# Performance work log

Hardware: AMD Instinct MI355X
Metric: run time of the kernel (lower is better)

## Reference

```python
"""Two-layer hybrid decoder trunk (causal), all SEQ positions at once.

Layer 0 (even): RMSNorm -> ONE combined input projection whose columns are
partitioned between two parallel head groups:
  A: chunked gMLP spatial gating (16 channel groups, causal 128x128 position
     mixing inside each 128-position chunk), widened by a SiLU gate path,
  B: Mamba-2 SSD (32 heads x 64, 4 B/C groups, state 128, causal depthwise
     conv on x/B/C, chunked scan, SiLU-gated grouped RMSNorm),
  branch outputs concatenated -> ONE output projection -> residual add.
Layer 1 (odd): RMSNorm -> one projection to q1/q2, k1/k2, v and a SiLU gate ->
  differential attention (16 heads, ALiBi on both softmax maps, learned lambda,
  per-head RMSNorm * (1 - lambda_init)) -> gate -> output projection -> residual.
Final RMSNorm.

Input x: (BATCH, SEQ, D_MODEL) float32. Output: (BATCH, SEQ, D_MODEL).
"""
import math
import jax, jax.numpy as jnp
from jax import lax

D_MODEL = 2048
BATCH = 8
SEQ = 2048
DEPTH = 2

CHUNK = 128
NORM_EPS = 1e-5

GMLP_WIDTH = D_MODEL
GMLP_GROUPS = 16
GMLP_GROUP_DIM = GMLP_WIDTH // GMLP_GROUPS
SSD_WIDTH = D_MODEL
SSD_HEAD_DIM = 64
SSD_HEADS = SSD_WIDTH // SSD_HEAD_DIM
SSD_GROUPS = 4
SSD_STATE = 128
SSD_CONV = 4
SSD_BC_DIM = SSD_GROUPS * SSD_STATE
SSD_CONV_DIM = SSD_WIDTH + 2 * SSD_BC_DIM
EVEN_MIX = GMLP_WIDTH + SSD_WIDTH
EVEN_SPLITS = (2 * GMLP_WIDTH,
               3 * GMLP_WIDTH,
               3 * GMLP_WIDTH + SSD_WIDTH,
               3 * GMLP_WIDTH + SSD_WIDTH + SSD_CONV_DIM)
EVEN_IN = EVEN_SPLITS[-1] + SSD_HEADS

DIFF_HEADS = 16
DIFF_HEAD_DIM = 64
DIFF_V_DIM = 2 * DIFF_HEAD_DIM
DIFF_WIDTH = DIFF_HEADS * DIFF_V_DIM
ODD_IN = 4 * DIFF_WIDTH


def rms_norm(x, g):
    xf = x.astype(jnp.float32)
    y = xf * lax.rsqrt(jnp.mean(xf * xf, axis=-1, keepdims=True) + NORM_EPS)
    return (y * g.astype(jnp.float32)).astype(x.dtype)


def layer_norm(x, g, b):
    xf = x.astype(jnp.float32)
    mu = jnp.mean(xf, axis=-1, keepdims=True)
    var = jnp.mean(jnp.square(xf - mu), axis=-1, keepdims=True)
    y = (xf - mu) * lax.rsqrt(var + NORM_EPS)
    return (y * g.astype(jnp.float32) + b.astype(jnp.float32)).astype(x.dtype)


def gated_group_rms_norm(y, z, g, n_groups):
    yz = y.astype(jnp.float32) * jax.nn.silu(z.astype(jnp.float32))
    shp = yz.shape
    yz = yz.reshape(shp[:-1] + (n_groups, shp[-1] // n_groups))
    yz = yz * lax.rsqrt(jnp.mean(yz * yz, axis=-1, keepdims=True) + NORM_EPS)
    return (yz.reshape(shp) * g.astype(jnp.float32)).astype(z.dtype)


def causal_depthwise_conv(x, w, bias):
    k = w.shape[0]
    out = lax.conv_general_dilated(
        x, w[:, None, :].astype(x.dtype), window_strides=(1,),
        padding=((k - 1, 0),), dimension_numbers=('NWC', 'WIO', 'NWC'),
        feature_group_count=x.shape[-1])
    return out + bias.astype(x.dtype)


def ssd_chunked_scan(x, dt, a, bmat, cmat):
    """Mamba-2 SSD. x: (b,L,H,P); dt: (b,L,H) f32; a: (H,) f32 (negative);
    bmat, cmat: (b,L,G,N). Head h uses group h // (H // G). Returns (b,L,H,P) f32."""
    b, L, H, P = x.shape
    G, N = bmat.shape[2], bmat.shape[3]
    R = H // G
    nc = L // CHUNK
    xdt = (x.astype(jnp.float32) * dt[..., None]).reshape(b, nc, CHUNK, G, R, P)
    adt = (dt * a).reshape(b, nc, CHUNK, G, R)
    a_cum = jnp.cumsum(adt, axis=2)
    bm = bmat.astype(jnp.float32).reshape(b, nc, CHUNK, G, N)
    cm = cmat.astype(jnp.float32).reshape(b, nc, CHUNK, G, N)
    causal = jnp.tril(jnp.ones((CHUNK, CHUNK), dtype=bool))
    seg = a_cum[:, :, :, None] - a_cum[:, :, None, :]
    decay = jnp.exp(jnp.where(causal[None, None, :, :, None, None], seg, -jnp.inf))
    cb = jnp.einsum('bclgn,bcsgn->bclsg', cm, bm)
    y_diag = jnp.einsum('bclsg,bclsgr,bcsgrp->bclgrp', cb, decay, xdt)
    decay_to_end = jnp.exp(a_cum[:, :, -1:] - a_cum)
    states = jnp.einsum('bclgn,bclgr,bclgrp->bcgrpn', bm, decay_to_end, xdt)
    chunk_decay = jnp.exp(a_cum[:, :, -1])

    def step(carry, inp):
        st, dec = inp
        return carry * dec[..., None, None] + st, carry

    init = jnp.zeros((b, G, R, P, N), jnp.float32)
    _, prev = lax.scan(step, init, (jnp.moveaxis(states, 1, 0), jnp.moveaxis(chunk_decay, 1, 0)))
    prev = jnp.moveaxis(prev, 0, 1)
    y_off = jnp.einsum('bclgn,bcgrpn,bclgr->bclgrp', cm, prev, jnp.exp(a_cum))
    return (y_diag + y_off).reshape(b, L, H, P)


def even_layer(x, norm_g, w_in, gmlp_ln_g, gmlp_ln_b, spatial_w, spatial_b,
               conv_w, conv_b, dt_bias, a_log, d_skip, ssm_norm_g, w_out):
    b, L, _ = x.shape
    h = rms_norm(x, norm_g)
    proj = h @ w_in.astype(h.dtype)
    uv, z_a, z_b, xbc, dt_raw = jnp.split(proj, list(EVEN_SPLITS), axis=-1)

    u, v = jnp.split(jax.nn.gelu(uv), 2, axis=-1)
    v = layer_norm(v, gmlp_ln_g, gmlp_ln_b)
    nc = L // CHUNK
    v = v.reshape(b, nc, CHUNK, GMLP_GROUPS, GMLP_GROUP_DIM)
    causal = jnp.tril(jnp.ones((CHUNK, CHUNK), dtype=bool))
    w_s = jnp.where(causal[None], spatial_w, 0).astype(v.dtype)
    v_mix = jnp.einsum('gts,bnsgc->bntgc', w_s, v) + spatial_b.T.astype(v.dtype)[None, None, :, :, None]
    y_a = u * v_mix.reshape(b, L, GMLP_WIDTH) * jax.nn.silu(z_a)

    xbc = jax.nn.silu(causal_depthwise_conv(xbc, conv_w, conv_b))
    xs, bmat, cmat = jnp.split(xbc, [SSD_WIDTH, SSD_WIDTH + SSD_BC_DIM], axis=-1)
    xs = xs.reshape(b, L, SSD_HEADS, SSD_HEAD_DIM)
    bmat = bmat.reshape(b, L, SSD_GROUPS, SSD_STATE)
    cmat = cmat.reshape(b, L, SSD_GROUPS, SSD_STATE)
    dt = jax.nn.softplus(dt_raw.astype(jnp.float32) + dt_bias.astype(jnp.float32))
    a = -jnp.exp(a_log.astype(jnp.float32))
    y = ssd_chunked_scan(xs, dt, a, bmat, cmat) + d_skip.astype(jnp.float32)[:, None] * xs.astype(jnp.float32)
    y_b = gated_group_rms_norm(y.reshape(b, L, SSD_WIDTH), z_b, ssm_norm_g, SSD_GROUPS)

    y_cat = jnp.concatenate([y_a, y_b.astype(y_a.dtype)], axis=-1)
    return x + (y_cat @ w_out.astype(y_cat.dtype)).astype(x.dtype)


def odd_layer(x, norm_g, w_in, lambda_q1, lambda_k1, lambda_q2, lambda_k2,
              subln_g, w_out, layer_idx):
    b, L, _ = x.shape
    h = rms_norm(x, norm_g)
    proj = h @ w_in.astype(h.dtype)
    q, k, v, gate = jnp.split(proj, 4, axis=-1)
    q = q.reshape(b, L, DIFF_HEADS, 2, DIFF_HEAD_DIM).transpose(0, 2, 3, 1, 4)
    k = k.reshape(b, L, DIFF_HEADS, 2, DIFF_HEAD_DIM).transpose(0, 2, 3, 1, 4)
    v = v.reshape(b, L, DIFF_HEADS, DIFF_V_DIM).transpose(0, 2, 1, 3)

    lambda_init = 0.8 - 0.6 * math.exp(-0.3 * layer_idx)
    lam = (jnp.exp(jnp.sum(lambda_q1.astype(jnp.float32) * lambda_k1.astype(jnp.float32)))
           - jnp.exp(jnp.sum(lambda_q2.astype(jnp.float32) * lambda_k2.astype(jnp.float32)))
           + lambda_init)
    slopes = 2.0 ** (-8.0 * (jnp.arange(DIFF_HEADS, dtype=jnp.float32) + 1.0) / DIFF_HEADS)
    scale = DIFF_HEAD_DIM ** -0.5

    outs = []
    for i in range(L // CHUNK):
        n_k = (i + 1) * CHUNK
        q_blk = q[:, :, :, i * CHUNK:n_k]
        s = jnp.einsum('bhiqd,bhikd->bhiqk', q_blk, k[:, :, :, :n_k]).astype(jnp.float32) * scale
        q_pos = i * CHUNK + jnp.arange(CHUNK)
        dist = (q_pos[:, None] - jnp.arange(n_k)[None, :]).astype(jnp.float32)
        s = s - slopes[:, None, None, None] * dist
        s = jnp.where(dist >= 0, s, -jnp.inf)
        p = jax.nn.softmax(s, axis=-1)
        attn = p[:, :, 0] - lam * p[:, :, 1]
        outs.append(jnp.einsum('bhqk,bhkv->bhqv', attn.astype(v.dtype), v[:, :, :n_k]))
    o = jnp.concatenate(outs, axis=2)
    o = rms_norm(o, subln_g) * (1.0 - lambda_init)
    o = o.transpose(0, 2, 1, 3).reshape(b, L, DIFF_WIDTH) * jax.nn.silu(gate)
    return x + (o @ w_out.astype(o.dtype)).astype(x.dtype)


def setup_inputs(seed: int = 0) -> dict:
    key = jax.random.key(seed)
    ks = jax.random.split(key, 24)
    f32 = jnp.float32
    nrm = lambda k, shp, s: jax.random.normal(k, shp, f32) * s
    x = jax.random.normal(ks[0], (BATCH, SEQ, D_MODEL), f32)
    causal = jnp.tril(jnp.ones((CHUNK, CHUNK), f32))
    dt = jnp.exp(jax.random.uniform(ks[9], (SSD_HEADS,), f32) * (math.log(0.1) - math.log(0.001)) + math.log(0.001))
    return {
        "x": x,
        "l0_norm_g": 1.0 + nrm(ks[1], (D_MODEL,), 0.02),
        "l0_w_in": nrm(ks[2], (D_MODEL, EVEN_IN), D_MODEL ** -0.5),
        "l0_gmlp_ln_g": 1.0 + nrm(ks[3], (GMLP_WIDTH,), 0.02),
        "l0_gmlp_ln_b": nrm(ks[4], (GMLP_WIDTH,), 0.02),
        "l0_spatial_w": nrm(ks[5], (GMLP_GROUPS, CHUNK, CHUNK), 1.0) * causal * lax.rsqrt(jnp.arange(1, CHUNK + 1, dtype=f32))[:, None],
        "l0_spatial_b": 1.0 + nrm(ks[6], (GMLP_GROUPS, CHUNK), 0.1),
        "l0_conv_w": nrm(ks[7], (SSD_CONV, SSD_CONV_DIM), SSD_CONV ** -0.5),
        "l0_conv_b": nrm(ks[8], (SSD_CONV_DIM,), 0.02),
        "l0_dt_bias": dt + jnp.log(-jnp.expm1(-dt)),
        "l0_a_log": jnp.log(jax.random.uniform(ks[10], (SSD_HEADS,), f32, 1.0, 16.0)),
        "l0_d_skip": 1.0 + nrm(ks[11], (SSD_HEADS,), 0.1),
        "l0_ssm_norm_g": 1.0 + nrm(ks[12], (SSD_WIDTH,), 0.02),
        "l0_w_out": nrm(ks[13], (EVEN_MIX, D_MODEL), EVEN_MIX ** -0.5),
        "l1_norm_g": 1.0 + nrm(ks[14], (D_MODEL,), 0.02),
        "l1_w_in": nrm(ks[15], (D_MODEL, ODD_IN), D_MODEL ** -0.5),
        "l1_lambda_q1": nrm(ks[16], (DIFF_HEAD_DIM,), 0.1),
        "l1_lambda_k1": nrm(ks[17], (DIFF_HEAD_DIM,), 0.1),
        "l1_lambda_q2": nrm(ks[18], (DIFF_HEAD_DIM,), 0.1),
        "l1_lambda_k2": nrm(ks[19], (DIFF_HEAD_DIM,), 0.1),
        "l1_subln_g": 1.0 + nrm(ks[20], (DIFF_V_DIM,), 0.02),
        "l1_w_out": nrm(ks[21], (DIFF_WIDTH, D_MODEL), DIFF_WIDTH ** -0.5),
        "final_norm_g": 1.0 + nrm(ks[22], (D_MODEL,), 0.02),
    }


def reference(x, l0_norm_g, l0_w_in, l0_gmlp_ln_g, l0_gmlp_ln_b, l0_spatial_w,
              l0_spatial_b, l0_conv_w, l0_conv_b, l0_dt_bias, l0_a_log, l0_d_skip,
              l0_ssm_norm_g, l0_w_out, l1_norm_g, l1_w_in, l1_lambda_q1,
              l1_lambda_k1, l1_lambda_q2, l1_lambda_k2, l1_subln_g, l1_w_out,
              final_norm_g):
    for layer in range(DEPTH):
        if layer % 2 == 0:
            x = even_layer(x, l0_norm_g, l0_w_in, l0_gmlp_ln_g, l0_gmlp_ln_b,
                           l0_spatial_w, l0_spatial_b, l0_conv_w, l0_conv_b,
                           l0_dt_bias, l0_a_log, l0_d_skip, l0_ssm_norm_g, l0_w_out)
        else:
            x = odd_layer(x, l1_norm_g, l1_w_in, l1_lambda_q1, l1_lambda_k1,
                          l1_lambda_q2, l1_lambda_k2, l1_subln_g, l1_w_out, layer)
    return rms_norm(x, final_norm_g)
```

## Files before the change

kernel.hip:

```cpp
#include <hip/hip_runtime.h>
#include <hip/hip_cooperative_groups.h>
#include <cstdio>
#include <cstdint>
#include <cmath>
namespace cg = cooperative_groups;
namespace pg8 {
#define PG8_LAS __attribute__((address_space(3)))
typedef unsigned short bf16_t;
typedef short bf16x8 __attribute__((ext_vector_type(8)));
typedef float f32x4 __attribute__((ext_vector_type(4)));
typedef unsigned u32x4 __attribute__((ext_vector_type(4)));
constexpr int BM = 256, BK = 64, HALF = 128, HTB = HALF * BK * 2  , STAGE_BYTES = 8 * HTB, NXCD = 8, WGM = 8;

__host__ __device__ __forceinline__ int lds_byte(int r, int c) { const int st = (r >> 4) * 2 + (c >> 5), rr = r & 15, cc = c & 31, ob = rr * 64 + cc * 2; return st * 1024 + (ob ^ (((ob >> 9) & 1) << 5)); }
__host__ __device__ __forceinline__ void stage_rc(int b, int& R, int& C) { const int st = b / 1024, sb = b % 1024, swz = sb ^ (((sb >> 9) & 1) << 5); R = (st >> 1) * 16 + swz / 64; C = (st & 1) * 32 + (swz % 64) / 2; }
__host__ __device__ __forceinline__ int perm32(int rho) { const int n = rho >> 4, i = rho & 15; return 8 * (i >> 2) + 4 * n + (i & 3); }

struct Unit { int pm, pn; };
struct Gemm { const bf16_t* A; const bf16_t* Bt; int M, N, K; };

struct StaticOrder {
    int nM, nN, nwg, G, c;
    __host__ __device__ void init(int M, int N, int G_, int c_) { nM = M / BM; nN = N / BM; nwg = nM * nN; G = G_; c = c_; }
    __host__ __device__ bool next(int i, Unit& u) const {
// ... 69 lines not shown
            const char* a3 = a2 + kstep; const char* b3 = b2 + kstep;
            if (last && has_next) S.a_ready(nxt);
            if constexpr (SP2) {
            PG8_LDB(B0, 0, 0); PG8_LDB(B1, 0, 1); PG8_SCHED; PG8_LDA(At, 0, 0); PG8_STAGE(PG8_SA(1, 1), a1 + hstep, voffA);
            PG8_WAIT_V(8); PG8_WAIT_L(0); PG8_BAR; PG8_MMA(0, 0, At, B0); PG8_MMA(0, 1, At, B1); PG8_BAR; PG8_SCHED;
            PG8_LDA(At, 0, 1); PG8_STAGE(PG8_SB(0, 0), b2, voffB); PG8_STAGE(PG8_SB(0, 1), b2 + hstep, voffB); PG8_STAGE(PG8_SA(0, 0), a2, voffA);
            PG8_WAIT_V(8); PG8_WAIT_L(0); PG8_BAR; PG8_MMA(1, 0, At, B0); PG8_MMA(1, 1, At, B1); PG8_BAR; PG8_SCHED;
            PG8_LDB(B0, 1, 0); PG8_LDB(B1, 1, 1); PG8_SCHED; PG8_LDA(At, 1, 0); PG8_STAGE(PG8_SA(0, 1), a2 + hstep, voffA);
            PG8_WAIT_V(8); PG8_WAIT_L(0); PG8_BAR; PG8_MMA(0, 0, At, B0); PG8_MMA(0, 1, At, B1); PG8_BAR; PG8_SCHED;
            PG8_LDA(At, 1, 1); PG8_STAGE(PG8_SB(1, 0), b3, voffB); PG8_STAGE(PG8_SB(1, 1), b3 + hstep, voffB); PG8_STAGE(PG8_SA(1, 0), a3, voffA);
            PG8_WAIT_V(8); PG8_WAIT_L(0); PG8_BAR; PG8_MMA(1, 0, At, B0); PG8_MMA(1, 1, At, B1); PG8_BAR; PG8_SCHED;
            } else {
            PG8_LDB(B0, 0, 0); PG8_SCHED; PG8_LDA(At, 0, 0); PG8_STAGE(PG8_SA(1, 1), a1 + hstep, voffA);
            PG8_WAIT_L(8); PG8_BAR; PG8_WAIT_L(0); PG8_MMA(0, 0, At, B0); PG8_BAR; PG8_SCHED;
            PG8_LDB(B1, 0, 1); PG8_STAGE(PG8_SB(0, 0), b2, voffB);
            PG8_BAR; PG8_WAIT_L(0); PG8_MMA(0, 1, At, B1); PG8_BAR;
            PG8_LDA(At, 0, 1); PG8_STAGE(PG8_SA(0, 0), a2, voffA);
            PG8_BAR; PG8_WAIT_L(0); PG8_MMA(1, 0, At, B0); PG8_BAR; PG8_SCHED;
            PG8_STAGE(PG8_SB(0, 1), b2 + hstep, voffB);
            PG8_WAIT_V(6); PG8_BAR; PG8_MMA(1, 1, At, B1); PG8_BAR;
            PG8_LDB(B0, 1, 0); PG8_SCHED; PG8_LDA(At, 1, 0); PG8_STAGE(PG8_SA(0, 1), a2 + hstep, voffA);
            PG8_WAIT_L(8); PG8_BAR; PG8_WAIT_L(0); PG8_MMA(0, 0, At, B0); PG8_BAR; PG8_SCHED;
            PG8_LDB(B1, 1, 1); PG8_STAGE(PG8_SB(1, 0), b3, voffB);
            PG8_BAR; PG8_WAIT_L(0); PG8_MMA(0, 1, At, B1); PG8_BAR;
            PG8_LDA(At, 1, 1); PG8_STAGE(PG8_SA(1, 0), a3, voffA);
            PG8_BAR; PG8_WAIT_L(0); PG8_MMA(1, 0, At, B0); PG8_BAR; PG8_SCHED;
            PG8_STAGE(PG8_SB(1, 1), b3 + hstep, voffB);
            PG8_WAIT_V(6); PG8_BAR; PG8_MMA(1, 1, At, B1); PG8_BAR;
            }
        }
        if constexpr (ALIGN_EPI) { if (wr == 0) PG8_BAR; }
        if constexpr (!Epi::AFTER_DRAIN) { E(acc, cur, wr, wc, fr, fq); S.done(cur); }
        if (!has_next) break;
#pragma unroll
        for (int a = 0; a < 2; ++a)
#pragma unroll
            for (int b = 0; b < 2; ++b)
#pragma unroll
                for (int m = 0; m < 4; ++m)
#pragma unroll
                    for (int n = 0; n < 2; ++n) acc[a][b][m][n] = (f32x4){0.f, 0.f, 0.f, 0.f};
        cur = nxt; cA = nA; cB = nB; ++ui;
        if constexpr (ALIGN_EPI) { if (wr == 1) PG8_BAR; }
    }
    PG8_WAIT_V(0);
    if constexpr (!ALIGN_EPI) { if (wr == 0) PG8_BAR; }
    PG8_BAR;
    if constexpr (Epi::AFTER_DRAIN) { E.fused(acc, cur, wr, wc, fr, fq, lds, wid, lane); S.done(cur); }
#undef PG8_SA
#undef PG8_SB
#undef PG8_STAGE
#undef PG8_LDA
#undef PG8_LDB
#undef PG8_MMA
#undef PG8_WAIT_V
#undef PG8_WAIT_L
#undef PG8_BAR
#undef PG8_SCHED
}
}

#define LAS __attribute__((address_space(3)))
typedef unsigned short bf16;
typedef unsigned u32x4 __attribute__((ext_vector_type(4)));
typedef unsigned u32x2 __attribute__((ext_vector_type(2)));
typedef float f32x4 __attribute__((ext_vector_type(4)));
typedef float f32x16 __attribute__((ext_vector_type(16)));
typedef short bf16x8 __attribute__((ext_vector_type(8)));
typedef short v4i16_t __attribute__((ext_vector_type(4)));

constexpr int M = 16384, DM = 2048, SEQ = 2048, NBATCH = 8, NCH = 16;
constexpr int N0P = 11264, N0R = 11296;
constexpr float EPS = 1e-5f;
constexpr float LOG2E = 1.4426950408889634f;
constexpr float QSCALE = 0.125f * LOG2E;
constexpr float LAMBDA_INIT = 0.35550906f;
constexpr size_t MiB = 1u << 20;
constexpr size_t WS_ST0 = 0, WS_ST1 = 128 * 1024, WS_ST2 = 192 * 1024, WS_CD = 256 * 1024, WS_LAM = 300 * 1024;
constexpr size_t WS_DT = 1 * MiB, WS_WSP = 3 * MiB, WS_W0IN = 4 * MiB, WS_W0OUT = 49 * MiB, WS_W1IN = 65 * MiB, WS_W1OUT = 97 * MiB;
constexpr size_t WS_YCAT = 105 * MiB, WS_ZA = 233 * MiB, WS_V = 297 * MiB, WS_H0 = 361 * MiB, WS_XT = 425 * MiB, WS_CN = 489 * MiB, WS_END = 505 * MiB;
constexpr size_t WS_Q = WS_YCAT, WS_K = WS_YCAT + 64 * MiB, WS_X1 = WS_ZA, WS_STATES = WS_V, WS_VT = WS_H0, WS_X1B = WS_H0, WS_O = WS_ZA, WS_VV = WS_XT;
constexpr size_t DO_XBC = 0, DO_BN = 96 * MiB, DO_BT = 112 * MiB, DO_PREV = 0, DO_G = 0;
constexpr int LDS_BYTES = 147456;

__device__ __forceinline__ unsigned pk2(float lo, float hi) {
    typedef float f2 __attribute__((ext_vector_type(2))); typedef __bf16 b2 __attribute__((ext_vector_type(2)));
    f2 v = {lo, hi}; b2 b = __builtin_convertvector(v, b2); return __builtin_bit_cast(unsigned, b);
}
__device__ __forceinline__ float bflo(unsigned u) { return __uint_as_float(u << 16); }
__device__ __forceinline__ float bfhi(unsigned u) { return __uint_as_float(u & 0xffff0000u); }
__device__ __forceinline__ void unpack8(u32x4 r, float* f) { f[0] = bflo(r.x); f[1] = bfhi(r.x); f[2] = bflo(r.y); f[3] = bfhi(r.y); f[4] = bflo(r.z); f[5] = bfhi(r.z); f[6] = bflo(r.w); f[7] = bfhi(r.w); }
__device__ __forceinline__ u32x4 pack8(const float* f) { u32x4 o; o.x = pk2(f[0], f[1]); o.y = pk2(f[2], f[3]); o.z = pk2(f[4], f[5]); o.w = pk2(f[6], f[7]); return o; }
__device__ __forceinline__ float fexp2(float x) { return __builtin_amdgcn_exp2f(x); }
__device__ __forceinline__ float gelu_f(float x) { const float z = 1.5957691216057308f * (x + 0.044715f * x * x * x); return x * __builtin_amdgcn_rcpf(1.0f + __expf(-z)); }
__device__ __forceinline__ float silu_f(float x) { return x * __builtin_amdgcn_rcpf(1.0f + __expf(-x)); }
__device__ __forceinline__ int crow(int r, int h) { return (r & 3) + 8 * (r >> 2) + 4 * h; }
__device__ __forceinline__ f32x16 mfma32(bf16x8 a, bf16x8 b, f32x16 c) { return __builtin_amdgcn_mfma_f32_32x32x16_bf16(a, b, c, 0, 0, 0); }
__device__ __forceinline__ bf16x8 ld_frag16(const bf16* p) { return __builtin_bit_cast(bf16x8, *(const u32x4*)p); }
__device__ __forceinline__ bf16x8 ld_frag8x2(const bf16* p) { const u32x2 lo = *(const u32x2*)p, hi = *(const u32x2*)(p + 8); u32x4 v; v.x = lo.x; v.y = lo.y; v.z = hi.x; v.w = hi.y; return __builtin_bit_cast(bf16x8, v); }
__device__ __forceinline__ bf16x8 pack_frag(const f32x16& x, int s) {
    u32x4 v; v.x = pk2(x[8 * s], x[8 * s + 1]); v.y = pk2(x[8 * s + 2], x[8 * s + 3]); v.z = pk2(x[8 * s + 4], x[8 * s + 5]); v.w = pk2(x[8 * s + 6], x[8 * s + 7]); return __builtin_bit_cast(bf16x8, v);
}
__device__ __forceinline__ float wave_sum(float v) {
#pragma unroll
    for (int o = 1; o < 64; o <<= 1) v += __shfl_xor(v, o);
    return v;
}
#define LDS_WAIT() asm volatile("s_waitcnt lgkmcnt(0)" ::: "memory")
__device__ __forceinline__ void atomic_addf(float* p, float v) { __hip_atomic_fetch_add(p, v, __ATOMIC_RELAXED, __HIP_MEMORY_SCOPE_AGENT); }

struct Params { const float* in[23]; float* out; unsigned char* ws; };
constexpr int PTAB_OFF = LDS_BYTES - 512;
__device__ __forceinline__ unsigned long long ptab_get(int i) {
    const unsigned long long v = ((const LAS unsigned long long*)(PTAB_OFF))[i];
    const unsigned lo = __builtin_amdgcn_readfirstlane((unsigned)v), hi = __builtin_amdgcn_readfirstlane((unsigned)(v >> 32));
    return ((unsigned long long)hi << 32) | lo;
}
struct PT {
    struct InTab { __device__ __forceinline__ const float* operator[](int i) const { return (const float*)(const __attribute__((address_space(1))) float*)ptab_get(i); } } in;
    float* out; unsigned char* ws;
    __device__ __forceinline__ PT() { out = (float*)(__attribute__((address_space(1))) float*)ptab_get(23); ws = (unsigned char*)(__attribute__((address_space(1))) unsigned char*)ptab_get(24); }
};

template <int ACT>
__device__ __forceinline__ void epi_tile_bf16(const f32x4 (&acc)[2][2][4][2], bf16* base, int pitch, int col0, int row0, float sc) {
#pragma unroll
    for (int ai = 0; ai < 2; ++ai)
#pragma unroll
        for (int m = 0; m < 4; ++m) {
            bf16* rowp = base + (size_t)(row0 + ai * 128 + m * 16) * pitch + col0;
#pragma unroll
            for (int bj = 0; bj < 2; ++bj) {
                float v[8];
#pragma unroll
                for (int j = 0; j < 4; ++j) { v[j] = acc[ai][bj][m][0][j]; v[4 + j] = acc[ai][bj][m][1][j]; }
#pragma unroll
                for (int j = 0; j < 8; ++j) { if (ACT == 1) v[j] = gelu_f(v[j]); else if (ACT == 2) v[j] = silu_f(v[j]); else if (ACT == 3) v[j] *= sc; }
                *(u32x4*)(rowp + bj * 128) = pack8(v);
            }
        }
}

struct EpiIn0 {
    static constexpr bool PERM = true, AFTER_DRAIN = false;
    bf16 *ycat, *vbuf, *za, *xbc; float* stats0;
    __device__ __forceinline__ void operator()(const f32x4 (&acc)[2][2][4][2], const pg8::Unit& u, int wr, int wc, int fr, int fq) const {
        const int pn = u.pn, row0 = u.pm * 256 + wr * 64 + fr, cl = wc * 32 + 8 * fq;
        if (pn < 8) { epi_tile_bf16<1>(acc, ycat, 4096, pn * 256 + cl, row0, 1.f); }
        else if (pn < 16) {
#pragma unroll
            for (int ai = 0; ai < 2; ++ai)
#pragma unroll
                for (int m = 0; m < 4; ++m) {
                    const int row = row0 + ai * 128 + m * 16;
                    bf16* rowp = vbuf + (size_t)row * 2048 + (pn - 8) * 256 + cl;
                    float s = 0.f, ss = 0.f;
#pragma unroll
                    for (int bj = 0; bj < 2; ++bj) {
                        float v[8];
#pragma unroll
                        for (int j = 0; j < 4; ++j) { v[j] = gelu_f(acc[ai][bj][m][0][j]); v[4 + j] = gelu_f(acc[ai][bj][m][1][j]); }
#pragma unroll
                        for (int j = 0; j < 8; ++j) { s += v[j]; ss += v[j] * v[j]; }
                        *(u32x4*)(rowp + bj * 128) = pack8(v);
                    }
                    s += __shfl_xor(s, 16); s += __shfl_xor(s, 32); ss += __shfl_xor(ss, 16); ss += __shfl_xor(ss, 32);
// ... 158 lines not shown
                for (int i = 0; i < 8; ++i) c8[i] = o[i][j];
                *(u32x4*)(vT + ((size_t)bc * 2048 + ch0 + j) * 128 + so * 8) = pack8(c8); }
        } else {
            const int sc0 = (k - 16) * 128 + co * 8;
            float cw[4][8], cb[8];
#pragma unroll
            for (int j = 0; j < 8; ++j) { cb[j] = p.in[8][sc0 + j];
#pragma unroll
                for (int kk = 0; kk < 4; ++kk) cw[kk][j] = p.in[7][kk * 3072 + sc0 + j]; }
            const int pos0 = (bc & 15) * 128 + so * 8;
            float xw[11][8];
#pragma unroll
            for (int ii = 0; ii < 11; ++ii) {
                if (pos0 - 3 + ii >= 0) unpack8(*(const u32x4*)(XBC + (size_t)(tok0 - 3 + ii) * 3072 + sc0), xw[ii]);
                else {
#pragma unroll
                    for (int j = 0; j < 8; ++j) xw[ii][j] = 0.f;
                }
            }
#pragma unroll
            for (int i = 0; i < 8; ++i)
#pragma unroll
                for (int j = 0; j < 8; ++j) { float a = cb[j];
#pragma unroll
                    for (int kk = 0; kk < 4; ++kk) a += cw[kk][j] * xw[i + kk][j];
                    o[i][j] = silu_f(a); }
            if (k < 32) {
#pragma unroll
                for (int j = 0; j < 8; ++j) { float c8[8];
#pragma unroll
                    for (int i = 0; i < 8; ++i) c8[i] = o[i][j];
                    *(u32x4*)(xT + ((size_t)bc * 2048 + sc0 + j) * 128 + so * 8) = pack8(c8); }
            } else if (k < 36) {
                const int n0 = sc0 - 2048;
#pragma unroll
                for (int i = 0; i < 8; ++i) *(u32x4*)(Bn + (size_t)(tok0 + i) * 512 + n0) = pack8(o[i]);
#pragma unroll
                for (int j = 0; j < 8; ++j) { float c8[8];
#pragma unroll
                    for (int i = 0; i < 8; ++i) c8[i] = o[i][j];
                    *(u32x4*)(BT + ((size_t)bc * 512 + n0 + j) * 128 + so * 8) = pack8(c8); }
            } else {
                const int n0 = sc0 - 2560;
#pragma unroll
                for (int i = 0; i < 8; ++i) *(u32x4*)(Cn + (size_t)(tok0 + i) * 512 + n0) = pack8(o[i]);
            }
        }
    }
}

__device__ __forceinline__ void chunk_cumsum(const float* DT, const float* a_log, int tok0, int hh, int lane, float& d0, float& d1, float& c0, float& c1, float& tot) {
    d0 = DT[(size_t)(tok0 + 2 * lane) * 32 + hh]; d1 = DT[(size_t)(tok0 + 2 * lane + 1) * 32 + hh];
    const float A = -__expf(a_log[hh]); const float x0 = d0 * A, x1 = d1 * A; float ps = x0 + x1;
#pragma unroll
    for (int o = 1; o < 64; o <<= 1) { const float t = __shfl_up(ps, o); if (lane >= o) ps += t; }
    c1 = ps; c0 = ps - x1; tot = __shfl(ps, 63);
}

__device__ __forceinline__ void phase_mix(const PT& p, LAS unsigned char* lds, int tid, int lane, int wave) {
    unsigned char* ws = p.ws; unsigned char* dob = (unsigned char*)p.out;
    const int r32 = lane & 31, h = lane >> 5;
    bf16* Ycat = (bf16*)(ws + WS_YCAT); const bf16* ZA = (const bf16*)(ws + WS_ZA); const bf16* Vb = (const bf16*)(ws + WS_V); const float* st0 = (const float*)(ws + WS_ST0); const bf16* Wsp = (const bf16*)(ws + WS_WSP);
    const bf16* xT = (const bf16*)(ws + WS_XT); const bf16* BT = (const bf16*)(dob + DO_BT); const float* DT = (const float*)(ws + WS_DT);
    bf16* ST = (bf16*)(ws + WS_STATES); float* CD = (float*)(ws + WS_CD);
    LAS float* wtab = (LAS float*)lds;
    constexpr int NG = 128 * 16, NS = NBATCH * 15 * 4;
    for (int it = blockIdx.x; it < NG + NS; it += gridDim.x) {
        if (it < NG) {
            const int bc = it >> 4, g = it & 15, cb = wave & 3, th = wave >> 2;
            const int ch0 = g * 128 + cb * 32;
            __syncthreads();
            {
                const int c16 = tid & 15; float lg[8], lb[8];
#pragma unroll
                for (int j = 0; j < 8; ++j) { lg[j] = p.in[3][g * 128 + 8 * c16 + j]; lb[j] = p.in[4][g * 128 + 8 * c16 + j]; }
#pragma unroll
                for (int i = 0; i < 4; ++i) {
                    const int row = (tid >> 4) + 32 * i; const size_t tokr = (size_t)bc * 128 + row;
                    float f[8]; unpack8(*(const u32x4*)(Vb + tokr * 2048 + g * 128 + 8 * c16), f);
                    const float mu = st0[2 * tokr] * (1.f / 2048.f), var = st0[2 * tokr + 1] * (1.f / 2048.f) - mu * mu, rs = rsqrtf(fmaxf(var, 0.f) + EPS);
#pragma unroll
                    for (int j = 0; j < 8; ++j) f[j] = (f[j] - mu) * rs * lg[j] + lb[j];
                    *(LAS u32x4*)(lds + row * 272 + 16 * c16) = pack8(f);
                }
            }
            __syncthreads();
            const LAS unsigned char* ap = lds + (8 * h + ((lane & 15) >> 2)) * 272 + (cb * 32 + 16 * ((lane >> 4) & 1)) * 2 + (lane & 3) * 8;
            f32x16 acc[2];
#pragma unroll
            for (int i = 0; i < 16; ++i) { acc[0][i] = 0.f; acc[1][i] = 0.f; }
#pragma unroll
            for (int st = 0; st < 8; ++st) {
                const v4i16_t lo = __builtin_amdgcn_ds_read_tr16_b64_v4i16((LAS v4i16_t*)(ap + 16 * st * 272)), hi = __builtin_amdgcn_ds_read_tr16_b64_v4i16((LAS v4i16_t*)(ap + (16 * st + 4) * 272));
                const bf16x8 a = {lo[0], lo[1], lo[2], lo[3], hi[0], hi[1], hi[2], hi[3]};
#pragma unroll
                for (int t2 = 0; t2 < 2; ++t2) { const int tb = 2 * th + t2;
                    if (st < 2 * (tb + 1)) { const bf16x8 b = ld_frag16(Wsp + ((size_t)g * 128 + tb * 32 + r32) * 128 + 16 * st + 8 * h); acc[t2] = mfma32(a, b, acc[t2]); } }
            }
#pragma unroll
            for (int t2 = 0; t2 < 2; ++t2) {
                const int t = (2 * th + t2) * 32 + r32; const size_t tok = (size_t)bc * 128 + t; const float sb = p.in[6][g * 128 + t];
#pragma unroll
                for (int qd = 0; qd < 4; ++qd) {
                    const int ch = ch0 + 8 * qd + 4 * h;
                    u32x2* up = (u32x2*)(Ycat + tok * 4096 + ch); const u32x2 uu = *up, zz = *(const u32x2*)(ZA + tok * 2048 + ch);
                    const float y0 = bflo(uu.x) * (acc[t2][4 * qd] + sb) * bflo(zz.x), y1 = bfhi(uu.x) * (acc[t2][4 * qd + 1] + sb) * bfhi(zz.x);
                    const float y2 = bflo(uu.y) * (acc[t2][4 * qd + 2] + sb) * bflo(zz.y), y3 = bfhi(uu.y) * (acc[t2][4 * qd + 3] + sb) * bfhi(zz.y);
                    u32x2 w; w.x = pk2(y0, y1); w.y = pk2(y2, y3); *up = w;
                }
            }
        } else {
            const int id = it - NG, b = id / 60, c = (id / 4) % 15, grp = id & 3; const int bc = b * 16 + c, tok0 = bc * 128;
            __syncthreads();
            { const int hh = grp * 8 + wave; float d0, d1, c0, c1, tot; chunk_cumsum(DT, p.in[10], tok0, hh, lane, d0, d1, c0, c1, tot);
              wtab[wave * 128 + 2 * lane] = d0 * __expf(tot - c0); wtab[wave * 128 + 2 * lane + 1] = d1 * __expf(tot - c1);
              if (lane == 0) CD[bc * 32 + hh] = __expf(tot); }
            __syncthreads();
#pragma unroll 1
            for (int tk = 0; tk < 2; ++tk) {
                const int r = (wave >> 1) + 4 * tk, pb = wave & 1, hh = grp * 8 + r;
                const bf16* ap = xT + ((size_t)bc * 2048 + hh * 64 + pb * 32 + r32) * 128 + 8 * h;
                const bf16* bp = BT + ((size_t)bc * 512 + grp * 128 + r32) * 128 + 8 * h;
                f32x16 acc[4];
#pragma unroll
                for (int nb = 0; nb < 4; ++nb)
#pragma unroll
                    for (int i = 0; i < 16; ++i) acc[nb][i] = 0.f;
#pragma unroll
                for (int st = 0; st < 8; ++st) {
                    float f[8]; unpack8(*(const u32x4*)(ap + 16 * st), f);
                    const f32x4 w0 = *(const LAS f32x4*)(wtab + r * 128 + 16 * st + 8 * h), w1 = *(const LAS f32x4*)(wtab + r * 128 + 16 * st + 8 * h + 4);
                    f[0] *= w0.x; f[1] *= w0.y; f[2] *= w0.z; f[3] *= w0.w; f[4] *= w1.x; f[5] *= w1.y; f[6] *= w1.z; f[7] *= w1.w;
                    const bf16x8 a = __builtin_bit_cast(bf16x8, pack8(f));
#pragma unroll
                    for (int nb = 0; nb < 4; ++nb) { const bf16x8 bfr = ld_frag16(bp + (size_t)nb * 32 * 128 + 16 * st); acc[nb] = mfma32(a, bfr, acc[nb]); }
                }
                bf16* sp = ST + ((size_t)(bc * 32 + hh) * 64 + pb * 32) * 128;
#pragma unroll
                for (int nb = 0; nb < 4; ++nb)
#pragma unroll
                    for (int i = 0; i < 16; ++i) sp[(size_t)crow(i, h) * 128 + nb * 32 + r32] = (bf16)(pk2(acc[nb][i], 0.f) & 0xffffu);
            }
        }
    }
}

__device__ __forceinline__ void phase_scan(const PT& p, int tid) {
    unsigned char* ws = p.ws; const bf16* ST = (const bf16*)(ws + WS_STATES); const float* CD = (const float*)(ws + WS_CD); bf16* PV = (bf16*)((unsigned char*)p.out + DO_PREV);
    for (int id = blockIdx.x * 512 + tid; id < NBATCH * 32 * 64 * 16; id += gridDim.x * 512) {
        const int b = id >> 15, rem = id & 32767, hh = rem >> 10;
        float run[8];
#pragma unroll
        for (int j = 0; j < 8; ++j) run[j] = 0.f;
#pragma unroll
        for (int c = 0; c < 16; ++c) {
            const size_t off = ((size_t)(b * 16 + c) * 32 * 64 * 16 + rem) * 8;
            *(u32x4*)(PV + off) = pack8(run);
            if (c < 15) { float s[8]; unpack8(*(const u32x4*)(ST + off), s); const float cd = CD[(b * 16 + c) * 32 + hh];
#pragma unroll
                for (int j = 0; j < 8; ++j) run[j] = run[j] * cd + s[j]; }
        }
    }
}

__device__ __forceinline__ void phase_ssd_y(const PT& p, LAS unsigned char* lds, int tid, int lane, int wave) {
    unsigned char* ws = p.ws; unsigned char* dob = (unsigned char*)p.out;
    const int r32 = lane & 31, h = lane >> 5;
    bf16* Ycat = (bf16*)(ws + WS_YCAT); const bf16* xT = (const bf16*)(ws + WS_XT); const bf16* Bn = (const bf16*)(dob + DO_BN); const bf16* Cn = (const bf16*)(ws + WS_CN);
    const bf16* PV = (const bf16*)(dob + DO_PREV); const float* DT = (const float*)(ws + WS_DT);
    LAS float* acum = (LAS float*)lds; LAS float* dtt = acum + 1024; LAS float* ssqp = dtt + 1024;
    for (int it = blockIdx.x; it < 128 * 4; it += gridDim.x) {
        const int bc = it >> 2, grp = it & 3, tok0 = bc * 128;
        __syncthreads();
        { const int hh = grp * 8 + wave; float d0, d1, c0, c1, tot; chunk_cumsum(DT, p.in[10], tok0, hh, lane, d0, d1, c0, c1, tot);
          acum[wave * 128 + 2 * lane] = c0; acum[wave * 128 + 2 * lane + 1] = c1; dtt[wave * 128 + 2 * lane] = d0; dtt[wave * 128 + 2 * lane + 1] = d1; }
        __syncthreads();
        const int pb = wave >> 2, lb = wave & 3, l = lb * 32 + r32; const size_t tok = (size_t)tok0 + l;
        bf16x8 cf[8];
#pragma unroll
        for (int st = 0; st < 8; ++st) cf[st] = ld_frag16(Cn + tok * 512 + grp * 128 + 16 * st + 8 * h);
        f32x16 X[4];
#pragma unroll
        for (int sb = 0; sb < 4; ++sb) {
#pragma unroll
            for (int i = 0; i < 16; ++i) X[sb][i] = 0.f;
            if (sb <= lb) {
#pragma unroll
                for (int st = 0; st < 8; ++st) X[sb] = mfma32(ld_frag16(Bn + ((size_t)tok0 + sb * 32 + r32) * 512 + grp * 128 + 16 * st + 8 * h), cf[st], X[sb]);
            }
        }
        float ssq = 0.f;
#pragma unroll 2
        for (int r = 0; r < 8; ++r) {
            const int hh = grp * 8 + r;
            f32x16 acc;
#pragma unroll
            for (int i = 0; i < 16; ++i) acc[i] = 0.f;
            const bf16* pp = PV + ((size_t)(bc * 32 + hh) * 64 + pb * 32 + r32) * 128 + 8 * h;
#pragma unroll
            for (int st = 0; st < 8; ++st) acc = mfma32(ld_frag16(pp + 16 * st), cf[st], acc);
            const float al = acum[r * 128 + l]; const float el = __expf(al); const float dsk = p.in[11][hh];
#pragma unroll
            for (int i = 0; i < 16; ++i) acc[i] *= el;
            const bf16* xrow = xT + ((size_t)bc * 2048 + hh * 64 + pb * 32 + r32) * 128 + 4 * h;
#pragma unroll
            for (int sb = 0; sb < 4; ++sb) {
                if (sb <= lb) {
                    f32x16 mm;
#pragma unroll
                    for (int qd = 0; qd < 4; ++qd) {
                        const int s0 = sb * 32 + 8 * qd + 4 * h;
                        const f32x4 as = *(const LAS f32x4*)(acum + r * 128 + s0), ds = *(const LAS f32x4*)(dtt + r * 128 + s0);
#pragma unroll
                        for (int j = 0; j < 4; ++j) { const float v = X[sb][4 * qd + j] * __expf(al - as[j]) * ds[j]; mm[4 * qd + j] = (s0 + j < l) ? v : ((s0 + j == l) ? v + dsk : 0.f); }
                    }
#pragma unroll
                    for (int s2 = 0; s2 < 2; ++s2) acc = mfma32(ld_frag8x2(xrow + sb * 32 + 16 * s2), pack_frag(mm, s2), acc);
                }
            }
#pragma unroll
            for (int qd = 0; qd < 4; ++qd) {
                const int ch = hh * 64 + pb * 32 + 8 * qd + 4 * h;
                u32x2* yp = (u32x2*)(Ycat + tok * 4096 + 2048 + ch); const u32x2 zz = *yp;
                const float y0 = acc[4 * qd] * bflo(zz.x), y1 = acc[4 * qd + 1] * bfhi(zz.x);
                const float y2 = acc[4 * qd + 2] * bflo(zz.y), y3 = acc[4 * qd + 3] * bfhi(zz.y);
                ssq += (y0 * y0 + y1 * y1) + (y2 * y2 + y3 * y3);
                u32x2 w; w.x = pk2(y0, y1); w.y = pk2(y2, y3); *yp = w;
            }
        }
        ssq += __shfl_xor(ssq, 32);
        if (h == 0) ssqp[pb * 128 + l] = ssq;
        __syncthreads();
        const float rs = rsqrtf((ssqp[l] + ssqp[128 + l]) * (1.f / 512.f) + EPS);
#pragma unroll 1
        for (int r = 0; r < 8; ++r) {
#pragma unroll
            for (int qd = 0; qd < 4; ++qd) {
                const int ch = (grp * 8 + r) * 64 + pb * 32 + 8 * qd + 4 * h;
                u32x2* yp = (u32x2*)(Ycat + tok * 4096 + 2048 + ch); const u32x2 yy = *yp; const f32x4 g = *(const f32x4*)(p.in[12] + ch);
                u32x2 w; w.x = pk2(bflo(yy.x) * rs * g.x, bfhi(yy.x) * rs * g.y); w.y = pk2(bflo(yy.y) * rs * g.z, bfhi(yy.y) * rs * g.w); *yp = w;
            }
        }
    }
}

constexpr int AK_PITCH = 272, AV_PITCH = 272, A_KOFF = 0, A_VOFF = 128 * AK_PITCH, A_STAGE = A_VOFF + 128 * AV_PITCH;
static_assert(2 * A_STAGE <= PTAB_OFF && 4 * 16384 <= A_STAGE, "attention LDS map");
__device__ __forceinline__ float max3f(float a, float b, float c) { return fmaxf(fmaxf(a, b), c); }
__device__ __forceinline__ void attn_unit(const PT& p, LAS unsigned char* lds, int tid, int lane, int wave, int b, int hd, int qb, float lam) {
    unsigned char* ws = p.ws;
    const bf16* Qb = (const bf16*)(ws + WS_Q); const bf16* Kb = (const bf16*)(ws + WS_K); const bf16* Vb = (const bf16*)(ws + WS_VV); const bf16* Gb = (const bf16*)((unsigned char*)p.out + DO_G);
    bf16* Ob = (bf16*)(ws + WS_O);
    const int r32 = lane & 31, h = lane >> 5, mp = wave >> 2, wq = wave & 3;
    const int qw0 = qb * 128 + 32 * wq, q = qw0 + r32; const unsigned tokq = (unsigned)(b * SEQ + q), tokb = (unsigned)(b * SEQ);
    const float slope2 = fexp2(-0.5f * (float)(hd + 1)) * LOG2E;
    bf16x8 qf[4];
#pragma unroll
    for (int ds = 0; ds < 4; ++ds) qf[ds] = ld_frag16(Qb + (tokq * 2048u + (unsigned)(hd * 128 + mp * 64 + 16 * ds + 8 * h)));
    float mrun = -INFINITY, lsum = 0.f;
    f32x16 oT[4];
#pragma unroll
    for (int db = 0; db < 4; ++db)
#pragma unroll
        for (int i = 0; i < 16; ++i) oT[db][i] = 0.f;
    const int ntiles = qb + 1;
    u32x4 preV[4], preK[4];
#define PREFETCH(t) do { \
        _Pragma("unroll") for (int i_ = 0; i_ < 4; ++i_) { const int pid_ = tid + 512 * i_, row_ = pid_ >> 4, c16_ = pid_ & 15; const unsigned go_ = (tokb + (unsigned)((t) * 128 + row_)) * 2048u + (unsigned)(hd * 128 + 8 * c16_); \
            preK[i_] = *(const u32x4*)(Kb + go_); preV[i_] = *(const u32x4*)(Vb + go_); } \
    } while (0)
    PREFETCH(0);
    const LAS unsigned char* kbase0 = lds + A_KOFF + r32 * AK_PITCH + (mp * 64 + 8 * h) * 2;
    const LAS unsigned char* vbase0 = lds + A_VOFF + (4 * h + ((lane & 15) >> 2)) * AV_PITCH + ((lane >> 4) & 1) * 32 + (lane & 3) * 8;
#define STAGE_WRITE(stg) do { \
        _Pragma("unroll") for (int i_ = 0; i_ < 4; ++i_) { const int pid_ = tid + 512 * i_, row_ = pid_ >> 4, c16_ = pid_ & 15; \
            *(LAS u32x4*)(lds + (stg) * A_STAGE + A_KOFF + row_ * AK_PITCH + 16 * c16_) = preK[i_]; *(LAS u32x4*)(lds + (stg) * A_STAGE + A_VOFF + row_ * AV_PITCH + 16 * c16_) = preV[i_]; } \
    } while (0)
    __syncthreads();
    STAGE_WRITE(0);
    asm volatile("" : "+v"(qf[0]), "+v"(qf[1]), "+v"(qf[2]), "+v"(qf[3]));
    __syncthreads();
#pragma unroll 1
    for (int t = 0; t < ntiles; ++t) {
        const int stg = t & 1;
        if (t + 1 < ntiles) PREFETCH(t + 1);
        const LAS unsigned char* kbase = kbase0 + stg * A_STAGE; const LAS unsigned char* vbase = vbase0 + stg * A_STAGE;
        const bool diag = (t == qb);
#pragma unroll 1
        for (int sub = 0; sub < 2; ++sub) {
            const int nact = diag ? min(2, max(0, wq + 1 - 2 * sub)) : 2;
            if (nact > 0) {
                float sl = slope2; asm volatile("" : "+v"(sl));
                const float bq = sl * (float)(t * 128 + sub * 64 + 4 * h - q);
                const LAS unsigned char* kb0 = kbase + sub * 64 * AK_PITCH; const LAS unsigned char* vb0 = vbase + sub * 64 * AV_PITCH;
                f32x16 s[2];
#pragma unroll
                for (int kb = 0; kb < 2; ++kb) {
                    if (kb < nact) {
                        const float bk = bq + sl * (float)(32 * kb);
#pragma unroll
                        for (int i = 0; i < 16; ++i) s[kb][i] = __builtin_fmaf(sl, (float)((i & 3) + 8 * (i >> 2)), bk);
#pragma unroll
                        for (int ds = 0; ds < 4; ++ds) s[kb] = mfma32(__builtin_bit_cast(bf16x8, *(const LAS u32x4*)(kb0 + kb * 32 * AK_PITCH + ds * 32)), qf[ds], s[kb]);
                    } else {
#pragma unroll
                        for (int i = 0; i < 16; ++i) s[kb][i] = -INFINITY;
                    }
                }
                if (diag) {
#pragma unroll
                    for (int kb = 0; kb < 2; ++kb) if (2 * sub + kb == wq) {
#pragma unroll
                        for (int i = 0; i < 16; ++i) if (crow(i, h) > r32) s[kb][i] = -INFINITY; }
                }
                float mx = -INFINITY;
#pragma unroll
                for (int kb = 0; kb < 2; ++kb)
#pragma unroll
                    for (int i = 0; i < 16; i += 2) mx = max3f(mx, s[kb][i], s[kb][i + 1]);
                mx = fmaxf(mx, __shfl_xor(mx, 32));
                const float mnew = fmaxf(mrun, mx), alpha = fexp2(mrun - mnew); mrun = mnew;
// ... 241 lines not shown
```

Baseline: 2.531 ms.

## Stage gMLP gate operands in LDS and split SSD-y work units across half-blocks

In the gMLP spatial-gating phase, the u and z tiles are loaded into LDS with coalesced 16-byte reads, combined there, and written back to Ycat with coalesced stores. This replaces scattered 8-byte global read-modify-writes. In the SSD output phase, each half of the block (4 waves) now owns a separate (chunk, group) unit and computes both 32-channel halves per wave. That removes the cross-wave partial-sum exchange through LDS and one barrier, and reuses each C fragment and mask fragment across two MFMAs. In exchange it uses more registers (two accumulators per wave) and more LDS per block.

```diff
diff --git a/kernel.hip b/kernel.hip
--- a/kernel.hip
+++ b/kernel.hip
@@ -175,6 +175,7 @@
 constexpr size_t WS_Q = WS_YCAT, WS_K = WS_YCAT + 64 * MiB, WS_X1 = WS_ZA, WS_STATES = WS_V, WS_VT = WS_H0, WS_X1B = WS_H0, WS_O = WS_ZA, WS_VV = WS_XT;
 constexpr size_t DO_XBC = 0, DO_BN = 96 * MiB, DO_BT = 112 * MiB, DO_PREV = 0, DO_G = 0;
 constexpr int LDS_BYTES = 147456;
+constexpr int GM_UOFF = 128 * 272, GM_ZOFF = 2 * 128 * 272;
 
 __device__ __forceinline__ unsigned pk2(float lo, float hi) {
     typedef float f2 __attribute__((ext_vector_type(2))); typedef __bf16 b2 __attribute__((ext_vector_type(2)));
@@ -499,6 +500,8 @@
 #pragma unroll
                     for (int j = 0; j < 8; ++j) f[j] = (f[j] - mu) * rs * lg[j] + lb[j];
                     *(LAS u32x4*)(lds + row * 272 + 16 * c16) = pack8(f);
+                    *(LAS u32x4*)(lds + GM_UOFF + row * 272 + 16 * c16) = *(const u32x4*)(Ycat + tokr * 4096 + g * 128 + 8 * c16);
+                    *(LAS u32x4*)(lds + GM_ZOFF + row * 272 + 16 * c16) = *(const u32x4*)(ZA + tokr * 2048 + g * 128 + 8 * c16);
                 }
             }
             __syncthreads();
@@ -516,16 +519,20 @@
             }
 #pragma unroll
             for (int t2 = 0; t2 < 2; ++t2) {
-                const int t = (2 * th + t2) * 32 + r32; const size_t tok = (size_t)bc * 128 + t; const float sb = p.in[6][g * 128 + t];
+                const int t = (2 * th + t2) * 32 + r32; const float sb = p.in[6][g * 128 + t];
 #pragma unroll
                 for (int qd = 0; qd < 4; ++qd) {
-                    const int ch = ch0 + 8 * qd + 4 * h;
-                    u32x2* up = (u32x2*)(Ycat + tok * 4096 + ch); const u32x2 uu = *up, zz = *(const u32x2*)(ZA + tok * 2048 + ch);
+                    const int cl = cb * 32 + 8 * qd + 4 * h;
+                    LAS u32x2* up = (LAS u32x2*)(lds + GM_UOFF + t * 272 + cl * 2); const u32x2 uu = *up, zz = *(const LAS u32x2*)(lds + GM_ZOFF + t * 272 + cl * 2);
                     const float y0 = bflo(uu.x) * (acc[t2][4 * qd] + sb) * bflo(zz.x), y1 = bfhi(uu.x) * (acc[t2][4 * qd + 1] + sb) * bfhi(zz.x);
                     const float y2 = bflo(uu.y) * (acc[t2][4 * qd + 2] + sb) * bflo(zz.y), y3 = bfhi(uu.y) * (acc[t2][4 * qd + 3] + sb) * bfhi(zz.y);
                     u32x2 w; w.x = pk2(y0, y1); w.y = pk2(y2, y3); *up = w;
                 }
             }
+            __syncthreads();
+            { const int c16 = tid & 15;
+#pragma unroll
+              for (int i = 0; i < 4; ++i) { const int row = (tid >> 4) + 32 * i; *(u32x4*)(Ycat + ((size_t)bc * 128 + row) * 4096 + g * 128 + 8 * c16) = *(const LAS u32x4*)(lds + GM_UOFF + row * 272 + 16 * c16); } }
         } else {
             const int id = it - NG, b = id / 60, c = (id / 4) % 15, grp = id & 3; const int bc = b * 16 + c, tok0 = bc * 128;
             __syncthreads();
@@ -582,17 +589,18 @@
 
 __device__ __forceinline__ void phase_ssd_y(const PT& p, LAS unsigned char* lds, int tid, int lane, int wave) {
     unsigned char* ws = p.ws; unsigned char* dob = (unsigned char*)p.out;
-    const int r32 = lane & 31, h = lane >> 5;
+    const int r32 = lane & 31, h = lane >> 5, half = wave >> 2, lb = wave & 3;
     bf16* Ycat = (bf16*)(ws + WS_YCAT); const bf16* xT = (const bf16*)(ws + WS_XT); const bf16* Bn = (const bf16*)(dob + DO_BN); const bf16* Cn = (const bf16*)(ws + WS_CN);
     const bf16* PV = (const bf16*)(dob + DO_PREV); const float* DT = (const float*)(ws + WS_DT);
-    LAS float* acum = (LAS float*)lds; LAS float* dtt = acum + 1024; LAS float* ssqp = dtt + 1024;
-    for (int it = blockIdx.x; it < 128 * 4; it += gridDim.x) {
-        const int bc = it >> 2, grp = it & 3, tok0 = bc * 128;
+    LAS float* acum = (LAS float*)lds + half * 2048; LAS float* dtt = acum + 1024;
+    for (int base = blockIdx.x * 2; base < 128 * 4; base += gridDim.x * 2) {
+        const int it = base + half, bc = it >> 2, grp = it & 3, tok0 = bc * 128;
         __syncthreads();
-        { const int hh = grp * 8 + wave; float d0, d1, c0, c1, tot; chunk_cumsum(DT, p.in[10], tok0, hh, lane, d0, d1, c0, c1, tot);
-          acum[wave * 128 + 2 * lane] = c0; acum[wave * 128 + 2 * lane + 1] = c1; dtt[wave * 128 + 2 * lane] = d0; dtt[wave * 128 + 2 * lane + 1] = d1; }
+#pragma unroll 1
+        for (int k = 0; k < 2; ++k) { const int r = lb + 4 * k, hh = grp * 8 + r; float d0, d1, c0, c1, tot; chunk_cumsum(DT, p.in[10], tok0, hh, lane, d0, d1, c0, c1, tot);
+          acum[r * 128 + 2 * lane] = c0; acum[r * 128 + 2 * lane + 1] = c1; dtt[r * 128 + 2 * lane] = d0; dtt[r * 128 + 2 * lane + 1] = d1; }
         __syncthreads();
-        const int pb = wave >> 2, lb = wave & 3, l = lb * 32 + r32; const size_t tok = (size_t)tok0 + l;
+        const int l = lb * 32 + r32; const size_t tok = (size_t)tok0 + l;
         bf16x8 cf[8];
 #pragma unroll
         for (int st = 0; st < 8; ++st) cf[st] = ld_frag16(Cn + tok * 512 + grp * 128 + 16 * st + 8 * h);
@@ -607,19 +615,24 @@
             }
         }
         float ssq = 0.f;
-#pragma unroll 2
+#pragma unroll 1
         for (int r = 0; r < 8; ++r) {
             const int hh = grp * 8 + r;
-            f32x16 acc;
-#pragma unroll
-            for (int i = 0; i < 16; ++i) acc[i] = 0.f;
-            const bf16* pp = PV + ((size_t)(bc * 32 + hh) * 64 + pb * 32 + r32) * 128 + 8 * h;
-#pragma unroll
-            for (int st = 0; st < 8; ++st) acc = mfma32(ld_frag16(pp + 16 * st), cf[st], acc);
+            f32x16 acc[2];
+#pragma unroll
+            for (int pb = 0; pb < 2; ++pb) {
+#pragma unroll
+                for (int i = 0; i < 16; ++i) acc[pb][i] = 0.f;
+                const bf16* pp = PV + ((size_t)(bc * 32 + hh) * 64 + pb * 32 + r32) * 128 + 8 * h;
+#pragma unroll
+                for (int st = 0; st < 8; ++st) acc[pb] = mfma32(ld_frag16(pp + 16 * st), cf[st], acc[pb]);
+            }
             const float al = acum[r * 128 + l]; const float el = __expf(al); const float dsk = p.in[11][hh];
 #pragma unroll
-            for (int i = 0; i < 16; ++i) acc[i] *= el;
-            const bf16* xrow = xT + ((size_t)bc * 2048 + hh * 64 + pb * 32 + r32) * 128 + 4 * h;
+            for (int pb = 0; pb < 2; ++pb)
+#pragma unroll
+                for (int i = 0; i < 16; ++i) acc[pb][i] *= el;
+            const bf16* xrow = xT + ((size_t)bc * 2048 + hh * 64 + r32) * 128 + 4 * h;
 #pragma unroll
             for (int sb = 0; sb < 4; ++sb) {
                 if (sb <= lb) {
@@ -632,28 +645,30 @@
                         for (int j = 0; j < 4; ++j) { const float v = X[sb][4 * qd + j] * __expf(al - as[j]) * ds[j]; mm[4 * qd + j] = (s0 + j < l) ? v : ((s0 + j == l) ? v + dsk : 0.f); }
                     }
 #pragma unroll
-                    for (int s2 = 0; s2 < 2; ++s2) acc = mfma32(ld_frag8x2(xrow + sb * 32 + 16 * s2), pack_frag(mm, s2), acc);
-                }
-            }
-#pragma unroll
-            for (int qd = 0; qd < 4; ++qd) {
-                const int ch = hh * 64 + pb * 32 + 8 * qd + 4 * h;
-                u32x2* yp = (u32x2*)(Ycat + tok * 4096 + 2048 + ch); const u32x2 zz = *yp;
-                const float y0 = acc[4 * qd] * bflo(zz.x), y1 = acc[4 * qd + 1] * bfhi(zz.x);
-                const float y2 = acc[4 * qd + 2] * bflo(zz.y), y3 = acc[4 * qd + 3] * bfhi(zz.y);
-                ssq += (y0 * y0 + y1 * y1) + (y2 * y2 + y3 * y3);
-                u32x2 w; w.x = pk2(y0, y1); w.y = pk2(y2, y3); *yp = w;
-            }
+                    for (int s2 = 0; s2 < 2; ++s2) { const bf16x8 bfr = pack_frag(mm, s2);
+#pragma unroll
+                        for (int pb = 0; pb < 2; ++pb) acc[pb] = mfma32(ld_frag8x2(xrow + (size_t)pb * 32 * 128 + sb * 32 + 16 * s2), bfr, acc[pb]); }
+                }
+            }
+#pragma unroll
+            for (int pb = 0; pb < 2; ++pb)
+#pragma unroll
+                for (int qd = 0; qd < 4; ++qd) {
+                    const int ch = hh * 64 + pb * 32 + 8 * qd + 4 * h;
+                    u32x2* yp = (u32x2*)(Ycat + tok * 4096 + 2048 + ch); const u32x2 zz = *yp;
+                    const float y0 = acc[pb][4 * qd] * bflo(zz.x), y1 = acc[pb][4 * qd + 1] * bfhi(zz.x);
+                    const float y2 = acc[pb][4 * qd + 2] * bflo(zz.y), y3 = acc[pb][4 * qd + 3] * bfhi(zz.y);
+                    ssq += (y0 * y0 + y1 * y1) + (y2 * y2 + y3 * y3);
+                    u32x2 w; w.x = pk2(y0, y1); w.y = pk2(y2, y3); *yp = w;
+                }
         }
         ssq += __shfl_xor(ssq, 32);
-        if (h == 0) ssqp[pb * 128 + l] = ssq;
-        __syncthreads();
-        const float rs = rsqrtf((ssqp[l] + ssqp[128 + l]) * (1.f / 512.f) + EPS);
+        const float rs = rsqrtf(ssq * (1.f / 512.f) + EPS);
 #pragma unroll 1
         for (int r = 0; r < 8; ++r) {
 #pragma unroll
-            for (int qd = 0; qd < 4; ++qd) {
-                const int ch = (grp * 8 + r) * 64 + pb * 32 + 8 * qd + 4 * h;
+            for (int pq = 0; pq < 8; ++pq) {
+                const int ch = (grp * 8 + r) * 64 + (pq >> 2) * 32 + 8 * (pq & 3) + 4 * h;
                 u32x2* yp = (u32x2*)(Ycat + tok * 4096 + 2048 + ch); const u32x2 yy = *yp; const f32x4 g = *(const f32x4*)(p.in[12] + ch);
                 u32x2 w; w.x = pk2(bflo(yy.x) * rs * g.x, bfhi(yy.x) * rs * g.y); w.y = pk2(bflo(yy.y) * rs * g.z, bfhi(yy.y) * rs * g.w); *yp = w;
             }
```

Result: no change. 2.511 ms (-0.8%).
